# Performance work log

Hardware: AMD Instinct MI355X
Metric: run time of the kernel (lower is better)

Reference implementation:

```python
import jax, jax.numpy as jnp
from jax import lax
import numpy as np

D_MODEL = 1024
BATCH = 8
SEQ = 2048
DEPTH = 1

GRID_W = 64
CTX_LEN = 256
HEAD_DIM = 64
ATTN_Q_HEADS = 8
ATTN_KV_HEADS = 2
ATTN_GROUP = ATTN_Q_HEADS // ATTN_KV_HEADS
WINDOW = 128
ATTN_BLOCK = 128
ROPE_BASE = 10000.0
DN_HEADS = 8
DN_HEAD_DIM = 64
CONV_W = 3
CHUNK = 64
N_DIR = 2
D_FF = 4 * D_MODEL
EPS = 1e-6
NEG_INF = -1e30

ATTN_WIDTH = ATTN_Q_HEADS * HEAD_DIM
KV_WIDTH = ATTN_KV_HEADS * HEAD_DIM
DN_WIDTH = DN_HEADS * DN_HEAD_DIM
IN_SPLITS = (ATTN_WIDTH, KV_WIDTH, KV_WIDTH, DN_WIDTH, DN_WIDTH, DN_WIDTH, DN_WIDTH,
             N_DIR * DN_HEADS, N_DIR * DN_HEADS, D_MODEL, D_MODEL)
IN_WIDTH = 4 * DN_WIDTH + ATTN_WIDTH + 2 * KV_WIDTH + 2 * N_DIR * DN_HEADS + 2 * D_MODEL


def rms_norm(x, g):
    xf = x.astype(jnp.float32)
    return xf * lax.rsqrt(jnp.mean(xf * xf, axis=-1, keepdims=True) + EPS) * g.astype(jnp.float32)


def l2_normalize(x):
    return x * lax.rsqrt(jnp.sum(x * x, axis=-1, keepdims=True) + EPS)


def split_cols(p):
    offsets = [int(o) for o in np.cumsum(IN_SPLITS)[:-1]]
    return jnp.split(p, offsets, axis=-1)


def axial_rope(x, row, col):
    half = HEAD_DIM // 2
    n_freq = half // 2
    freqs = ROPE_BASE ** (-jnp.arange(n_freq, dtype=jnp.float32) / n_freq)

    def rot(xh, pos):
        ang = pos.astype(jnp.float32)[:, None] * freqs
        cos = jnp.cos(ang)[None, :, None, :]
        sin = jnp.sin(ang)[None, :, None, :]
        x1, x2 = xh[..., :n_freq], xh[..., n_freq:]
        return jnp.concatenate([x1 * cos - x2 * sin, x1 * sin + x2 * cos], axis=-1)

    return jnp.concatenate([rot(x[..., :half], row), rot(x[..., half:], col)], axis=-1)


def centred_short_conv(x, w):
    pad = CONV_W // 2
    T = x.shape[1]
    xp = jnp.pad(x, ((0, 0), (pad, CONV_W - 1 - pad), (0, 0)))
    y = sum(xp[:, tap:tap + T] * w[tap] for tap in range(CONV_W))
    return jax.nn.silu(y)


def gated_delta_chunked(q, k, v, g_log, beta, s0):
    B, T, H, dk = q.shape
    n = T // CHUNK

    def chunks(a):
        return jnp.moveaxis(a.reshape((B, n, CHUNK, H) + a.shape[3:]), 3, 1)

    qc, kc, vc = chunks(q), chunks(k), chunks(v)
    gc, bc = chunks(g_log), chunks(beta)
    G = jnp.cumsum(gc, axis=-1)
    idx = jnp.arange(CHUNK)
    strict = idx[:, None] > idx[None, :]
    incl = idx[:, None] >= idx[None, :]
    diff = G[..., :, None] - G[..., None, :]
    dec_strict = jnp.where(strict, jnp.exp(jnp.where(strict, diff, 0.0)), 0.0)
    dec_incl = jnp.where(incl, jnp.exp(jnp.where(incl, diff, 0.0)), 0.0)
    kk = jnp.einsum('bhnid,bhnjd->bhnij', kc, kc)
    t_mat = jnp.eye(CHUNK, dtype=jnp.float32) + bc[..., :, None] * dec_strict * kk
    eG = jnp.exp(G)
    w_mat = lax.linalg.triangular_solve(t_mat, (bc * eG)[..., None] * kc, left_side=True, lower=True,
                                        unit_diagonal=True)
    u_v = lax.linalg.triangular_solve(t_mat, bc[..., None] * vc, left_side=True, lower=True,
                                      unit_diagonal=True)
    intra = dec_incl * jnp.einsum('bhnid,bhnjd->bhnij', qc, kc)
    q_dec = eG[..., None] * qc
    g_last = G[..., -1]
    k_tail = jnp.exp(g_last[..., None] - G)[..., None] * kc

    def step(S, xs):
        w_c, uv_c, qd_c, intra_c, kt_c, gl_c = xs
        u = uv_c - jnp.einsum('bhck,bhkv->bhcv', w_c, S)
        o = jnp.einsum('bhck,bhkv->bhcv', qd_c, S) + jnp.einsum('bhij,bhjv->bhiv', intra_c, u)
        S = jnp.exp(gl_c)[..., None, None] * S + jnp.einsum('bhck,bhcv->bhkv', kt_c, u)
        return S, o

    xs = tuple(jnp.moveaxis(a, 2, 0) for a in (w_mat, u_v, q_dec, intra, k_tail, g_last))
    s_final, o = lax.scan(step, s0, xs)
    o = jnp.transpose(o, (1, 0, 3, 2, 4)).reshape(B, T, H, v.shape[-1])
    return o, s_final


def bidir_delta(q, k, v, g, beta, s0_f, s0_b):
    o_f, s_f = gated_delta_chunked(q, k, v, g[:, :, 0], beta[:, :, 0], s0_f)
    flip = lambda a: jnp.flip(a, axis=1)
    o_b, s_b = gated_delta_chunked(flip(q), flip(k), flip(v), flip(g[:, :, 1]), flip(beta[:, :, 1]), s0_b)
    return o_f + flip(o_b), s_f, s_b


def window_ctx_attention(q, k, v, k_ctx, v_ctx, sink):
    B, S = q.shape[:2]
    L = k_ctx.shape[1]
    nb = S // ATTN_BLOCK
    qb = q.reshape(B, nb, ATTN_BLOCK, ATTN_KV_HEADS, ATTN_GROUP, HEAD_DIM)

    def band(a):
        ap = jnp.pad(a, ((0, 0), (ATTN_BLOCK, ATTN_BLOCK), (0, 0), (0, 0)))
        ap = ap.reshape(B, nb + 2, ATTN_BLOCK, ATTN_KV_HEADS, HEAD_DIM)
        return jnp.concatenate([ap[:, :-2], ap[:, 1:-1], ap[:, 2:]], axis=2)

    kb, vb = band(k), band(v)
    blk = jnp.arange(nb)[:, None, None]
    qpos = blk * ATTN_BLOCK + jnp.arange(ATTN_BLOCK)[None, :, None]
    kpos = (blk - 1) * ATTN_BLOCK + jnp.arange(3 * ATTN_BLOCK)[None, None, :]
    valid = (jnp.abs(qpos - kpos) <= WINDOW) & (kpos >= 0) & (kpos < S)
    scale = HEAD_DIM ** -0.5
    s_loc = jnp.einsum('bnqgrd,bnkgd->bngrqk', qb, kb) * scale
    s_loc = jnp.where(valid[None, :, None, None], s_loc, NEG_INF)
    s_ctx = jnp.einsum('bnqgrd,bkgd->bngrqk', qb, k_ctx) * scale
    s_sink = jnp.broadcast_to(sink.reshape(ATTN_KV_HEADS, ATTN_GROUP)[None, None, :, :, None, None],
                              s_loc.shape[:-1] + (1,))
    p = jax.nn.softmax(jnp.concatenate([s_loc, s_ctx, s_sink], axis=-1).astype(jnp.float32), axis=-1)
    n_loc = 3 * ATTN_BLOCK
    o = (jnp.einsum('bngrqk,bnkgd->bnqgrd', p[..., :n_loc], vb)
         + jnp.einsum('bngrqk,bkgd->bnqgrd', p[..., n_loc:n_loc + L], v_ctx))
    return o.reshape(B, S, ATTN_WIDTH)


def ctx_self_attention(q, k, v, sink):
    B, L = q.shape[:2]
    qg = q.reshape(B, L, ATTN_KV_HEADS, ATTN_GROUP, HEAD_DIM)
    s = jnp.einsum('bqgrd,bkgd->bgrqk', qg, k) * HEAD_DIM ** -0.5
    s_sink = jnp.broadcast_to(sink.reshape(ATTN_KV_HEADS, ATTN_GROUP)[None, :, :, None, None], s.shape[:-1] + (1,))
    p = jax.nn.softmax(jnp.concatenate([s, s_sink], axis=-1).astype(jnp.float32), axis=-1)
    o = jnp.einsum('bgrqk,bkgd->bqgrd', p[..., :L], v)
    return o.reshape(B, L, ATTN_WIDTH)


def trunk_layer(x, ctx, c, c_ctx, w_ada, b_ada, g_norm1, w_in, q_norm_g, k_norm_g, attn_sink, conv_w,
                a_log, dt_bias, dn_norm_g, w_br_attn, w_br_dn, w_out, g_norm2, w_mlp1, w_mlp2, update_ctx):
    B, S = x.shape[:2]
    L = ctx.shape[1]
    rows = S // GRID_W
    row = jnp.broadcast_to(jnp.arange(rows)[:, None], (rows, GRID_W)).reshape(-1)
    col = jnp.broadcast_to(jnp.arange(GRID_W)[None, :], (rows, GRID_W)).reshape(-1)

    mod = jax.nn.silu(c.astype(jnp.float32)) @ w_ada + b_ada
    mod_c = jax.nn.silu(c_ctx.astype(jnp.float32)) @ w_ada + b_ada
    sh1, sc1, gt1, sh2, sc2, gt2 = [m[:, None] for m in jnp.split(mod, 6, axis=-1)]
    csh1, csc1, cgt1, csh2, csc2, cgt2 = jnp.split(mod_c, 6, axis=-1)

    h = rms_norm(x, g_norm1) * (1.0 + sc1) + sh1
    hc = rms_norm(ctx, g_norm1) * (1.0 + csc1) + csh1
    aq, ak, av, dq, dk, dv, dz, da, db, ga, gd = split_cols(h @ w_in)
    caq, cak, cav, cdq, cdk, cdv, cdz, cda, cdb, cga, cgd = split_cols(hc @ w_in)

    def heads(a, n_heads):
        return a.reshape(a.shape[0], a.shape[1], n_heads, HEAD_DIM)

    q_a = axial_rope(rms_norm(heads(aq, ATTN_Q_HEADS), q_norm_g), row, col)
    k_a = axial_rope(rms_norm(heads(ak, ATTN_KV_HEADS), k_norm_g), row, col)
    v_a = heads(av, ATTN_KV_HEADS)
    k_ac = rms_norm(heads(cak, ATTN_KV_HEADS), k_norm_g)
    v_ac = heads(cav, ATTN_KV_HEADS)
    y_attn = window_ctx_attention(q_a, k_a, v_a, k_ac, v_ac, attn_sink)

    def dn_inputs(pq, pk, pv, pa, pb):
        qkv = centred_short_conv(jnp.concatenate([pq, pk, pv], axis=-1), conv_w)
        q_d, k_d, v_d = jnp.split(qkv, 3, axis=-1)
        q_d = l2_normalize(heads(q_d, DN_HEADS)) * DN_HEAD_DIM ** -0.5
        k_d = l2_normalize(heads(k_d, DN_HEADS))
        v_d = heads(v_d, DN_HEADS)
        T = pq.shape[1]
        beta = jax.nn.sigmoid(pb.reshape(pb.shape[0], T, N_DIR, DN_HEADS))
        g = -jnp.exp(a_log) * jax.nn.softplus(pa.reshape(pa.shape[0], T, N_DIR, DN_HEADS) + dt_bias)
        return q_d, k_d, v_d, g, beta

    s_zero = jnp.zeros((B, DN_HEADS, DN_HEAD_DIM, DN_HEAD_DIM), jnp.float32)
    o_dc, s_cf, s_cb = bidir_delta(*dn_inputs(cdq, cdk, cdv, cda, cdb), s_zero, s_zero)
    o_dl, _, _ = bidir_delta(*dn_inputs(dq, dk, dv, da, db), s_cf, s_cb)

    def merge(y_a, o_d, z, gate_a, gate_d):
        y_d = (rms_norm(o_d, dn_norm_g) * jax.nn.silu(heads(z, DN_HEADS))).reshape(z.shape)
        y = jax.nn.sigmoid(gate_a) * (y_a @ w_br_attn) + jax.nn.sigmoid(gate_d) * (y_d @ w_br_dn)
        return y @ w_out

    def mlp(s, shift, scale_m):
        hm = rms_norm(s, g_norm2) * (1.0 + scale_m) + shift
        return jnp.square(jax.nn.relu(hm @ w_mlp1)) @ w_mlp2

    x_new = x.astype(jnp.float32) + gt1 * merge(y_attn, o_dl, dz, ga, gd)
    x_new = x_new + gt2 * mlp(x_new, sh2, sc2)

    if update_ctx:
        q_ac = rms_norm(heads(caq, ATTN_Q_HEADS), q_norm_g)
        y_attn_c = ctx_self_attention(q_ac, k_ac, v_ac, attn_sink)
        ctx = ctx.astype(jnp.float32) + cgt1 * merge(y_attn_c, o_dc, cdz, cga, cgd)
        ctx = ctx + cgt2 * mlp(ctx, csh2, csc2)
    return x_new, ctx


def setup_inputs(seed: int = 0) -> dict:
    key = jax.random.key(seed)
    ks = jax.random.split(key, 24)
    f32 = jnp.float32
    nrm = lambda k, shape, s: jax.random.normal(k, shape, f32) * s
    dt = jnp.exp(jax.random.uniform(ks[12], (DEPTH, N_DIR, DN_HEADS), f32, np.log(1e-3), np.log(1e-1)))
    return {
        "x": nrm(ks[0], (BATCH, SEQ, D_MODEL), 1.0),
        "c": nrm(ks[1], (BATCH, D_MODEL), 1.0),
        "ctx": nrm(ks[2], (BATCH, CTX_LEN, D_MODEL), 1.0),
        "c_ctx": nrm(ks[3], (D_MODEL,), 1.0),
        "w_ada": nrm(ks[4], (DEPTH, D_MODEL, 6 * D_MODEL), 0.5 * D_MODEL ** -0.5),
        "b_ada": nrm(ks[5], (DEPTH, 6 * D_MODEL), 0.02),
        "g_norm1": 1.0 + nrm(ks[6], (DEPTH, D_MODEL), 0.1),
        "w_in": nrm(ks[7], (DEPTH, D_MODEL, IN_WIDTH), D_MODEL ** -0.5),
# ... rest of the reference not shown
```

## Files before the change

### kernel.hip

```cpp
#include <hip/hip_runtime.h>
#include <hip/hip_cooperative_groups.h>
#include <cstdio>
#include <cstdint>
namespace cg = cooperative_groups;

namespace pg8 {
#define PG8_LAS __attribute__((address_space(3)))
typedef unsigned short bf16_t;
typedef short bf16x8 __attribute__((ext_vector_type(8)));
typedef float f32x4 __attribute__((ext_vector_type(4)));
typedef unsigned u32x4 __attribute__((ext_vector_type(4)));
constexpr int BM = 256, BK = 64, HALF = 128, HTB = HALF * BK * 2  , STAGE_BYTES = 8 * HTB, NXCD = 8, WGM = 8;

__host__ __device__ __forceinline__ int lds_byte(int r, int c) { const int st = (r >> 4) * 2 + (c >> 5), rr = r & 15, cc = c & 31, ob = rr * 64 + cc * 2; return st * 1024 + (ob ^ (((ob >> 9) & 1) << 5)); }
__host__ __device__ __forceinline__ void stage_rc(int b, int& R, int& C) { const int st = b / 1024, sb = b % 1024, swz = sb ^ (((sb >> 9) & 1) << 5); R = (st >> 1) * 16 + swz / 64; C = (st & 1) * 32 + (swz % 64) / 2; }
__host__ __device__ __forceinline__ int perm32(int rho) { const int n = rho >> 4, i = rho & 15; return 8 * (i >> 2) + 4 * n + (i & 3); }

struct Unit { int pm, pn; };
struct Gemm { const bf16_t* A; const bf16_t* Bt; int M, N, K; int nt = 0, jt = 0; size_t ja = 0, jb = 0; };


typedef unsigned u32x2 __attribute__((ext_vector_type(2)));
typedef short s16x4 __attribute__((ext_vector_type(4)));
__device__ __forceinline__ unsigned pk2(float a, float b) { typedef __bf16 bv2 __attribute__((ext_vector_type(2))); bv2 v; v[0] = (__bf16)a; v[1] = (__bf16)b; return __builtin_bit_cast(unsigned, v); }
__device__ __forceinline__ float lo16(unsigned u) { return __uint_as_float(u << 16); }
__device__ __forceinline__ float hi16(unsigned u) { return __uint_as_float(u & 0xffff0000u); }
__device__ __forceinline__ float bf2f(bf16_t v) { return __uint_as_float(((unsigned)v) << 16); }

__device__ __forceinline__ void map_static(int L, int nwg, int nN, int& pm, int& pn) {
    const int q = nwg / NXCD, xcd = L % NXCD, off = L / NXCD, wgid = xcd * q + off;
    const int nig = WGM * nN, gid = wgid / nig; pm = gid * WGM + ((wgid % nig) % WGM); pn = (wgid % nig) / WGM;
}
struct SchedStd {
    int nN, nwg, G, c;
    __device__ __forceinline__ bool next(int i, Unit& u) const { const long L = (long)i * G + c; if (L >= nwg) return false; map_static((int)L, nwg, nN, u.pm, u.pn); return true; }
    __device__ __forceinline__ void a_ready(const Unit&) const {}
    __device__ __forceinline__ void done(const Unit&) const {}
};
struct SchedIn {
    int G, c;
    __device__ __forceinline__ bool next(int i, Unit& u) const {
        const long L = (long)i * G + c; if (L >= 1256) return false;
        if (L < 1216) map_static((int)L, 1216, 19, u.pm, u.pn);
        else { const int Lc = (int)L - 1216, t = Lc >> 3; u.pm = 64 + (Lc & 7); u.pn = t == 0 ? 2 : t + 4; }
        return true;
    }
    __device__ __forceinline__ void a_ready(const Unit&) const {}
    __device__ __forceinline__ void done(const Unit&) const {}
};
struct SchedBr {
    int G, c;
    __device__ __forceinline__ bool next(int i, Unit& u) const {
        const long L = (long)(i >> 1) * G + c; if (L >= 256) return false; const int br = i & 1; int pm, pn; map_static((int)L, 256, 4, pm, pn);
        u.pm = pm + 64 * br; u.pn = pn + 4 * br; return true;
    }
    __device__ __forceinline__ void a_ready(const Unit&) const {}
    __device__ __forceinline__ void done(const Unit&) const {}
};

struct EpiP { bf16_t* AQ; bf16_t* AKV; bf16_t* DQKV; bf16_t* DZ; bf16_t* GATES; bf16_t* Y; float* AB; const float* x; const float* mod; float* out; bf16_t* ACT; const float* g2; bf16_t* H2; float* rowsq; const float* bias; };
template <int MODE> struct Epi {
    static constexpr bool PERM = true, AFTER_DRAIN = false, HAS_MID = (MODE == 1);
    EpiP p;
    __device__ __forceinline__ void operator()(const f32x4 (&acc)[2][2][4][2], const Unit& u, int wr, int wc, int fr, int fq) const {
        if (MODE == 0) {
            const int pn = u.pn; const int row0 = u.pm * BM + wr * 64 + fr;
            if (pn >= 11) {
                const int colg = (pn - 11) * 128 + wc * 32 + 8 * fq;
#pragma unroll
                for (int ai = 0; ai < 2; ++ai)
#pragma unroll
                    for (int m = 0; m < 4; ++m) { bf16_t* rp = p.GATES + (size_t)(row0 + ai * HALF + m * 16) * 2048 + colg; f32x4 rr[2], sd[2];
#pragma unroll
                        for (int n = 0; n < 2; ++n)
#pragma unroll
                            for (int j = 0; j < 4; ++j) { const float ga = fminf(fmaxf(acc[ai][0][m][n][j], -30.f), 30.f), gd = fminf(fmaxf(acc[ai][1][m][n][j], -30.f), 30.f);
                                const float ea = 1.0f + __expf(-ga), ed = 1.0f + __expf(-gd), ia = __builtin_amdgcn_rcpf(ea); rr[n][j] = ed * ia; sd[n][j] = __builtin_amdgcn_rcpf(ed); }
                        u32x4 w; w.x = pk2(rr[0][0], rr[0][1]); w.y = pk2(rr[0][2], rr[0][3]); w.z = pk2(rr[1][0], rr[1][1]); w.w = pk2(rr[1][2], rr[1][3]); *(u32x4*)rp = w;
                        w.x = pk2(sd[0][0], sd[0][1]); w.y = pk2(sd[0][2], sd[0][3]); w.z = pk2(sd[1][0], sd[1][1]); w.w = pk2(sd[1][2], sd[1][3]); *(u32x4*)(rp + 1024) = w; }
                return;
            }
            bf16_t* base; int ld, cofs;
            if (pn < 2) { base = p.AQ; ld = 512; cofs = 0; } else if (pn == 2) { base = p.AKV; ld = 256; cofs = 512; } else if (pn < 9) { base = p.DQKV; ld = 1536; cofs = 768; }
            else { base = p.DZ; ld = 512; cofs = 2304; }
            const int colt = pn * BM - cofs + wc * 32 + 8 * fq;
#pragma unroll
            for (int ai = 0; ai < 2; ++ai)
#pragma unroll
                for (int m = 0; m < 4; ++m) { bf16_t* rp = base + (size_t)(row0 + ai * HALF + m * 16) * ld + colt;
#pragma unroll
                    for (int bj = 0; bj < 2; ++bj) { const f32x4 v0 = acc[ai][bj][m][0], v1 = acc[ai][bj][m][1];
                        u32x4 w; w.x = pk2(v0[0], v0[1]); w.y = pk2(v0[2], v0[3]); w.z = pk2(v1[0], v1[1]); w.w = pk2(v1[2], v1[3]); *(u32x4*)(rp + bj * HALF) = w; } }
        } else if (MODE == 1) {
            const int row0 = u.pm * BM + wr * 64 + fr, col0 = u.pn * BM + wc * 32 + 8 * fq;
#pragma unroll
            for (int ai = 0; ai < 2; ++ai)
#pragma unroll
                for (int m = 0; m < 4; ++m) { const size_t r = (size_t)(row0 + ai * HALF + m * 16); const bf16_t* gp = p.GATES + r * 2048 + 1024 + col0; bf16_t* yp = p.Y + r * 1024 + col0;
#pragma unroll
                    for (int bj = 0; bj < 2; ++bj) { const f32x4 a0 = acc[ai][bj][m][0], a1 = acc[ai][bj][m][1]; const u32x4 g = *(const u32x4*)(gp + bj * HALF);
                        u32x4 w; w.x = pk2(lo16(g.x) * a0[0], hi16(g.x) * a0[1]); w.y = pk2(lo16(g.y) * a0[2], hi16(g.y) * a0[3]); w.z = pk2(lo16(g.z) * a1[0], hi16(g.z) * a1[1]); w.w = pk2(lo16(g.w) * a1[2], hi16(g.w) * a1[3]);
                        *(u32x4*)(yp + bj * HALF) = w; } }
        } else if (MODE == 2) {
            const int row0 = u.pm * BM + wr * 64 + fr, col0 = u.pn * BM + wc * 32 + 8 * fq; const float* mb = p.mod + (size_t)(u.pm >> 3) * 6144 + col0;
            f32x4 gv[2][2], hv[2][2];
#pragma unroll
            for (int bj = 0; bj < 2; ++bj)
#pragma unroll
                for (int n = 0; n < 2; ++n) { gv[bj][n] = *(const f32x4*)(mb + 2048 + bj * HALF + n * 4); hv[bj][n] = *(const f32x4*)(p.g2 + col0 + bj * HALF + n * 4) * (*(const f32x4*)(mb + 4096 + bj * HALF + n * 4) + 1.0f); }
#pragma unroll
            for (int ai = 0; ai < 2; ++ai)
#pragma unroll
                for (int m = 0; m < 4; ++m) { const int row = row0 + ai * HALF + m * 16; const size_t off = (size_t)row * 1024 + col0; float ss = 0.f;
#pragma unroll
                    for (int bj = 0; bj < 2; ++bj) { f32x4 a2[2];
#pragma unroll
                        for (int n = 0; n < 2; ++n) { const f32x4 b = *(const f32x4*)(p.x + off + bj * HALF + n * 4); const f32x4 x1 = b + gv[bj][n] * acc[ai][bj][m][n];
                            *(f32x4*)(p.out + off + bj * HALF + n * 4) = x1; ss += x1[0] * x1[0] + x1[1] * x1[1] + x1[2] * x1[2] + x1[3] * x1[3]; a2[n] = x1 * hv[bj][n]; }
                        u32x4 w; w.x = pk2(a2[0][0], a2[0][1]); w.y = pk2(a2[0][2], a2[0][3]); w.z = pk2(a2[1][0], a2[1][1]); w.w = pk2(a2[1][2], a2[1][3]); *(u32x4*)(p.H2 + off + bj * HALF) = w; }
                    ss += __shfl_xor(ss, 16); ss += __shfl_xor(ss, 32); if (fq == 0) atomicAdd(p.rowsq + row, ss); }
        } else if (MODE == 4) {
            const int row0 = u.pm * BM + wr * 64 + fr, col0 = u.pn * BM + wc * 32 + 8 * fq; const float* gt = p.mod + (size_t)(u.pm >> 3) * 6144 + 5120 + col0;
            f32x4 gv[2][2];
#pragma unroll
            for (int bj = 0; bj < 2; ++bj)
#pragma unroll
                for (int n = 0; n < 2; ++n) gv[bj][n] = *(const f32x4*)(gt + bj * HALF + n * 4);
#pragma unroll
            for (int ai = 0; ai < 2; ++ai)
#pragma unroll
                for (int m = 0; m < 4; ++m) { const size_t off = (size_t)(row0 + ai * HALF + m * 16) * 1024 + col0;
#pragma unroll
                    for (int bj = 0; bj < 2; ++bj)
#pragma unroll
                        for (int n = 0; n < 2; ++n) { const f32x4 b = *(const f32x4*)(p.out + off + bj * HALF + n * 4);
                            *(f32x4*)(p.out + off + bj * HALF + n * 4) = b + gv[bj][n] * acc[ai][bj][m][n]; } }
        } else {
            const int row0 = u.pm * BM + wr * 64 + fr, col0 = u.pn * BM + wc * 32 + 8 * fq; const float* bp = p.bias + (size_t)(u.pm >> 3) * 4096 + col0;
            f32x4 bv[2][2];
#pragma unroll
            for (int bj = 0; bj < 2; ++bj)
#pragma unroll
                for (int n = 0; n < 2; ++n) bv[bj][n] = *(const f32x4*)(bp + bj * HALF + n * 4);
#pragma unroll
            for (int ai = 0; ai < 2; ++ai)
#pragma unroll
                for (int m = 0; m < 4; ++m) { const int row = row0 + ai * HALF + m * 16; bf16_t* rp = p.ACT + (size_t)row * 4096 + col0; const float rstd = rsqrtf(p.rowsq[row] * (1.0f / 1024.0f) + 1e-6f);
#pragma unroll
                    for (int bj = 0; bj < 2; ++bj) { f32x4 v0 = acc[ai][bj][m][0] * rstd + bv[bj][0], v1 = acc[ai][bj][m][1] * rstd + bv[bj][1];
#pragma unroll
                        for (int j = 0; j < 4; ++j) { const float t0 = fmaxf(v0[j], 0.f), t1 = fmaxf(v1[j], 0.f); v0[j] = t0 * t0; v1[j] = t1 * t1; }
                        u32x4 w; w.x = pk2(v0[0], v0[1]); w.y = pk2(v0[2], v0[3]); w.z = pk2(v1[0], v1[1]); w.w = pk2(v1[2], v1[3]); *(u32x4*)(rp + bj * HALF) = w; } }
        }
    }
    __device__ __forceinline__ void mid(f32x4 (&acc)[2][2][4][2], const Unit& u, int wr, int wc, int fr, int fq) const {
        const int row0 = u.pm * BM + wr * 64 + fr, col0 = u.pn * BM + wc * 32 + 8 * fq;
        const bf16_t* gp = p.GATES + (size_t)row0 * 2048 + col0;
#pragma unroll
        for (int ai = 0; ai < 2; ++ai)
#pragma unroll
            for (int m = 0; m < 4; ++m) { asm volatile("" : "+v"(gp));
#pragma unroll
                for (int bj = 0; bj < 2; ++bj) { const u32x4 g = *(const u32x4*)(gp + bj * HALF);
                    acc[ai][bj][m][0][0] *= lo16(g.x); acc[ai][bj][m][0][1] *= hi16(g.x); acc[ai][bj][m][0][2] *= lo16(g.y); acc[ai][bj][m][0][3] *= hi16(g.y);
                    acc[ai][bj][m][1][0] *= lo16(g.z); acc[ai][bj][m][1][1] *= hi16(g.z); acc[ai][bj][m][1][2] *= lo16(g.w); acc[ai][bj][m][1][3] *= hi16(g.w); }
                gp += (m == 3 ? (HALF - 48) : 16) * 2048;
                if (m == 1 || m == 3) asm volatile("" ::: "memory"); }
    }
};

template <class Epi, class Sched, bool ALIGN_EPI = false, bool SP2 = false>
__device__ __forceinline__ void gemm_phase(PG8_LAS unsigned char* lds, const Gemm g, const Sched& S, const Epi& E) {
    int tid_ = threadIdx.x; asm volatile("" : "+v"(tid_)); const int tid = tid_, wid = __builtin_amdgcn_readfirstlane(tid >> 6), lane = tid & 63, wr = wid >> 2, wc = wid & 3, fr = lane & 15, fq = lane >> 4;
    const int K = g.K, nt = g.nt ? g.nt : K / BK;
    unsigned voffA[2], voffB[2];
#pragma unroll
    for (int i = 0; i < 2; ++i) { int R, C; stage_rc(tid * 16 + i * 8192, R, C); const int Rb = Epi::PERM ? ((R & ~31) + perm32(R & 31)) : R;
        voffA[i] = (unsigned)(R * K + C) * 2u; voffB[i] = (unsigned)(Rb * K + C) * 2u; }
    const size_t kstep = (size_t)(BK * 2);
    const size_t hstep = (size_t)HALF * K * 2;
    const size_t tstep = 2 * hstep;
    const unsigned ldsw = (unsigned)wid * 1024u;
    const int aoff = lds_byte(wr * 64 + fr, fq * 8), boff = lds_byte(wc * 32 + fr, fq * 8);
#define PG8_SA(b, h) (((b) * 2 + (h)) * HTB)
#define PG8_SB(b, h) ((4 + (b) * 2 + (h)) * HTB)
#define PG8_STAGE(bufoff, gbase, voff) do { _Pragma("unroll") for (int _i = 0; _i < 2; ++_i) \
        __builtin_amdgcn_global_load_lds((const unsigned*)((const char*)(gbase) + (voff)[_i]), (PG8_LAS unsigned*)(lds + (bufoff) + ldsw + _i * 8192), 16, 0, 0); } while (0)
#define PG8_LDA(dst, b, h) do { _Pragma("unroll") for (int m = 0; m < 4; ++m) _Pragma("unroll") for (int k = 0; k < 2; ++k) dst[m][k] = *(const PG8_LAS bf16x8*)(lds + PG8_SA(b, h) + aoff + m * 2048 + k * 1024); } while (0)
#define PG8_LDB(dst, b, h) do { _Pragma("unroll") for (int n = 0; n < 2; ++n) _Pragma("unroll") for (int k = 0; k < 2; ++k) dst[n][k] = *(const PG8_LAS bf16x8*)(lds + PG8_SB(b, h) + boff + n * 2048 + k * 1024); } while (0)
#define PG8_MMA(ai, bj, At, Bt) do { __builtin_amdgcn_s_setprio(1); _Pragma("unroll") for (int m = 0; m < 4; ++m) _Pragma("unroll") for (int n = 0; n < 2; ++n) _Pragma("unroll") for (int k = 0; k < 2; ++k) \
        acc[ai][bj][m][n] = __builtin_amdgcn_mfma_f32_16x16x32_bf16(Bt[n][k], At[m][k], acc[ai][bj][m][n], 0, 0, 0); __builtin_amdgcn_s_setprio(0); } while (0)
#define PG8_WAIT_V(n) asm volatile("s_waitcnt vmcnt(" #n ")" ::: "memory")
#define PG8_WAIT_L(n) asm volatile("s_waitcnt lgkmcnt(" #n ")" ::: "memory")
#define PG8_BAR __builtin_amdgcn_s_barrier()
#define PG8_SCHED __builtin_amdgcn_sched_barrier(0)
    Unit cur, nxt; int ui = 0;
    if (!S.next(0, cur)) return;
    f32x4 acc[2][2][4][2];
#pragma unroll
    for (int a = 0; a < 2; ++a)
#pragma unroll
        for (int b = 0; b < 2; ++b)
#pragma unroll
            for (int m = 0; m < 4; ++m)
#pragma unroll
                for (int n = 0; n < 2; ++n) acc[a][b][m][n] = (f32x4){0.f, 0.f, 0.f, 0.f};
    bf16x8 At[4][2], B0[2][2], B1[2][2];
    const char* cA = (const char*)g.A + (size_t)cur.pm * tstep; const char* cB = (const char*)g.Bt + (size_t)cur.pn * tstep;
    S.a_ready(cur);
    if constexpr (SP2) {
        PG8_STAGE(PG8_SB(0, 0), cB, voffB); PG8_STAGE(PG8_SB(0, 1), cB + hstep, voffB); PG8_STAGE(PG8_SA(0, 0), cA, voffA); PG8_STAGE(PG8_SA(0, 1), cA + hstep, voffA);
        if (wr == 1) PG8_BAR;
        PG8_WAIT_V(2); PG8_BAR;
        PG8_STAGE(PG8_SB(1, 0), cB + kstep, voffB); PG8_STAGE(PG8_SA(1, 0), cA + kstep, voffA); PG8_STAGE(PG8_SB(1, 1), cB + hstep + kstep, voffB);
        PG8_WAIT_V(6); PG8_BAR;
    } else {
        PG8_STAGE(PG8_SB(0, 0), cB, voffB); PG8_STAGE(PG8_SA(0, 0), cA, voffA); PG8_STAGE(PG8_SB(0, 1), cB + hstep, voffB); PG8_STAGE(PG8_SA(0, 1), cA + hstep, voffA);
        if (wr == 1) PG8_BAR;
        PG8_WAIT_V(4); PG8_BAR;
        PG8_STAGE(PG8_SB(1, 0), cB + kstep, voffB); PG8_STAGE(PG8_SA(1, 0), cA + kstep, voffA); PG8_STAGE(PG8_SB(1, 1), cB + hstep + kstep, voffB);
        PG8_WAIT_V(6); PG8_BAR;
    }
    for (;;) {
        const bool has_next = S.next(ui + 1, nxt);
        const char* nA = has_next ? (const char*)g.A + (size_t)nxt.pm * tstep : cA; const char* nB = has_next ? (const char*)g.Bt + (size_t)nxt.pn * tstep : cB;
        for (int t = 0; t < nt; t += 2) {
            const bool last = (t == nt - 2);
            const size_t j1a = (g.jt && t + 1 >= g.jt) ? g.ja : 0, j2a = (g.jt && t + 2 >= g.jt) ? g.ja : 0, j2b = (g.jt && t + 2 >= g.jt) ? g.jb : 0;
            const char* a1 = cA + (size_t)(t + 1) * kstep + j1a;
            const char* a2 = last ? nA : cA + (size_t)(t + 2) * kstep + j2a; const char* b2 = last ? nB : cB + (size_t)(t + 2) * kstep + j2b;
            if constexpr (Epi::HAS_MID) { if (g.jt && t == g.jt) E.mid(acc, cur, wr, wc, fr, fq); }
            const char* a3 = a2 + kstep; const char* b3 = b2 + kstep;
            if (last && has_next) S.a_ready(nxt);
            if constexpr (SP2) {
            PG8_LDB(B0, 0, 0); PG8_LDB(B1, 0, 1); PG8_SCHED; PG8_LDA(At, 0, 0); PG8_STAGE(PG8_SA(1, 1), a1 + hstep, voffA);
            PG8_WAIT_V(8); PG8_WAIT_L(0); PG8_BAR; PG8_MMA(0, 0, At, B0); PG8_MMA(0, 1, At, B1); PG8_BAR; PG8_SCHED;
            PG8_LDA(At, 0, 1); PG8_STAGE(PG8_SB(0, 0), b2, voffB); PG8_STAGE(PG8_SB(0, 1), b2 + hstep, voffB); PG8_STAGE(PG8_SA(0, 0), a2, voffA);
            PG8_WAIT_V(8); PG8_WAIT_L(0); PG8_BAR; PG8_MMA(1, 0, At, B0); PG8_MMA(1, 1, At, B1); PG8_BAR; PG8_SCHED;
            PG8_LDB(B0, 1, 0); PG8_LDB(B1, 1, 1); PG8_SCHED; PG8_LDA(At, 1, 0); PG8_STAGE(PG8_SA(0, 1), a2 + hstep, voffA);
            PG8_WAIT_V(8); PG8_WAIT_L(0); PG8_BAR; PG8_MMA(0, 0, At, B0); PG8_MMA(0, 1, At, B1); PG8_BAR; PG8_SCHED;
            PG8_LDA(At, 1, 1); PG8_STAGE(PG8_SB(1, 0), b3, voffB); PG8_STAGE(PG8_SB(1, 1), b3 + hstep, voffB); PG8_STAGE(PG8_SA(1, 0), a3, voffA);
            PG8_WAIT_V(8); PG8_WAIT_L(0); PG8_BAR; PG8_MMA(1, 0, At, B0); PG8_MMA(1, 1, At, B1); PG8_BAR; PG8_SCHED;
            } else {
            PG8_LDB(B0, 0, 0); PG8_SCHED; PG8_LDA(At, 0, 0); PG8_STAGE(PG8_SA(1, 1), a1 + hstep, voffA);
            PG8_WAIT_L(8); PG8_BAR; PG8_WAIT_L(0); PG8_MMA(0, 0, At, B0); PG8_BAR; PG8_SCHED;
            PG8_LDB(B1, 0, 1); PG8_STAGE(PG8_SB(0, 0), b2, voffB);
            PG8_BAR; PG8_WAIT_L(0); PG8_MMA(0, 1, At, B1); PG8_BAR;
            PG8_LDA(At, 0, 1); PG8_STAGE(PG8_SA(0, 0), a2, voffA);
            PG8_BAR; PG8_WAIT_L(0); PG8_MMA(1, 0, At, B0); PG8_BAR; PG8_SCHED;
            PG8_STAGE(PG8_SB(0, 1), b2 + hstep, voffB);
            PG8_WAIT_V(6); PG8_BAR; PG8_MMA(1, 1, At, B1); PG8_BAR;
            PG8_LDB(B0, 1, 0); PG8_SCHED; PG8_LDA(At, 1, 0); PG8_STAGE(PG8_SA(0, 1), a2 + hstep, voffA);
            PG8_WAIT_L(8); PG8_BAR; PG8_WAIT_L(0); PG8_MMA(0, 0, At, B0); PG8_BAR; PG8_SCHED;
            PG8_LDB(B1, 1, 1); PG8_STAGE(PG8_SB(1, 0), b3, voffB);
            PG8_BAR; PG8_WAIT_L(0); PG8_MMA(0, 1, At, B1); PG8_BAR;
            PG8_LDA(At, 1, 1); PG8_STAGE(PG8_SA(1, 0), a3, voffA);
            PG8_BAR; PG8_WAIT_L(0); PG8_MMA(1, 0, At, B0); PG8_BAR; PG8_SCHED;
            PG8_STAGE(PG8_SB(1, 1), b3 + hstep, voffB);
            PG8_WAIT_V(6); PG8_BAR; PG8_MMA(1, 1, At, B1); PG8_BAR;
            }
        }
        if constexpr (ALIGN_EPI) { if (wr == 0) PG8_BAR; }
        if constexpr (!Epi::AFTER_DRAIN) { E(acc, cur, wr, wc, fr, fq); S.done(cur); }
        if (!has_next) break;
#pragma unroll
        for (int a = 0; a < 2; ++a)
#pragma unroll
            for (int b = 0; b < 2; ++b)
#pragma unroll
                for (int m = 0; m < 4; ++m)
#pragma unroll
                    for (int n = 0; n < 2; ++n) acc[a][b][m][n] = (f32x4){0.f, 0.f, 0.f, 0.f};
        cur = nxt; cA = nA; cB = nB; ++ui;
        if constexpr (ALIGN_EPI) { if (wr == 1) PG8_BAR; }
    }
    PG8_WAIT_V(0);
    if constexpr (!ALIGN_EPI) { if (wr == 0) PG8_BAR; }
    PG8_BAR;
    if constexpr (Epi::AFTER_DRAIN) { E.fused(acc, cur, wr, wc, fr, fq, lds, wid, lane); S.done(cur); }
#undef PG8_SA
#undef PG8_SB
#undef PG8_STAGE
#undef PG8_LDA
#undef PG8_LDB
#undef PG8_MMA
#undef PG8_WAIT_V
#undef PG8_WAIT_L
#undef PG8_BAR
#undef PG8_SCHED
}
}

namespace mk {
using pg8::bf16_t; using pg8::bf16x8; using pg8::f32x4; using pg8::u32x4; using pg8::u32x2; using pg8::s16x4; using pg8::pk2; using pg8::lo16; using pg8::hi16; using pg8::bf2f;
#define DI __device__ __forceinline__
#define MFMA16(a, b, c) __builtin_amdgcn_mfma_f32_16x16x32_bf16((a), (b), (c), 0, 0, 0)
constexpr int NT = 512;
#ifndef GEMM_SP2
#define GEMM_SP2 true
#endif
#ifndef GEMM_ALIGN
#define GEMM_ALIGN true
#endif
constexpr size_t MiB = (size_t)1 << 20;
constexpr size_t WS_CTL = 0, WS_MOD = 65536, WS_TAB = 512 * 1024, WS_AB = 1 * MiB, WS_AQ = 4 * MiB, WS_AKV = 20 * MiB, WS_DQKV = 29 * MiB, WS_DZ = 83 * MiB, WS_WIN = 99 * MiB, WS_H = 109 * MiB,
                 WS_PREP = 99 * MiB, WS_SC = 243 * MiB, WS_YD = 20 * MiB, WS_OF = 36 * MiB, WS_OB = 52 * MiB, WS_WBR = 76 * MiB, WS_WOUT = 78 * MiB, WS_WM1 = 68 * MiB, WS_WM2 = 247 * MiB,

                 WS_Y = 119 * MiB, WS_H2 = 4 * MiB, WS_ROWSQ = 320 * 1024, WS_BIAS = 384 * 1024, WS_ACT = 119 * MiB, WS_END = 255 * MiB;
constexpr int LDS_BYTES = 131072 + 1024 + 18432;
constexpr float LOG2E = 1.4426950408889634f;

struct Params { const float* in[21]; float* out; unsigned char* ws; };

DI bf16x8 pack8(const f32x4 a, const f32x4 b) { u32x4 r; r.x = pk2(a[0], a[1]); r.y = pk2(a[2], a[3]); r.z = pk2(b[0], b[1]); r.w = pk2(b[2], b[3]); return __builtin_bit_cast(bf16x8, r); }
DI bf16x8 pack8r(const f32x4 a, const f32x4 b) { u32x4 r; r.x = pk2(a[3], a[2]); r.y = pk2(a[1], a[0]); r.z = pk2(b[3], b[2]); r.w = pk2(b[1], b[0]); return __builtin_bit_cast(bf16x8, r); }
DI bf16_t f2bf(float v) { return (bf16_t)(pk2(v, 0.f) & 0xffffu); }
DI float silu(float v) { return v / (1.0f + __expf(-v)); }
#define LBAR() asm volatile("s_waitcnt lgkmcnt(0)\n\ts_barrier" ::: "memory")

struct ConvT { const float* src; bf16_t* dst; int ldsrc, ldk, k0, n0, mode; };
DI void conv_load(const ConvT& c, int tid, float (&r)[16]) {
#pragma unroll
    for (int i = 0; i < 16; ++i) { const int e = tid + NT * i, kk = e >> 7, nn = e & 127, n = c.n0 + nn; int sc = n;
        if (c.mode == 1) { if (n >= 2816 && n < 4864) { const int t = n - 2816, gt = t >> 8, j = t & 255; sc = j < 128 ? 2848 + 128 * gt + j : 3872 + 128 * gt + (j - 128); } else sc = n < 2816 ? n : (n < 4896 ? n - 2048 : -1); }
        r[i] = sc >= 0 ? c.src[(size_t)(c.k0 + kk) * c.ldsrc + sc] : 0.f; }
}
#define CONV_TILES(first, stride, ntiles, DEC, tile, HOOK) do { int tid_ = threadIdx.x; asm volatile("" : "+v"(tid_)); const int ctid = tid_; float cr[16]; int ct = (first); \
    if (ct < (ntiles)) { const ConvT c0 = DEC(ct); conv_load(c0, ctid, cr); } \
    for (; ct < (ntiles); ct += (stride)) { const ConvT cc = DEC(ct); \
        _Pragma("unroll") for (int i = 0; i < 16; ++i) { const int e = ctid + NT * i; (tile)[(e >> 7) * 129 + (e & 127)] = cr[i]; } \
        LBAR(); \
        if (ct + (stride) < (ntiles)) { const ConvT cn = DEC(ct + (stride)); conv_load(cn, ctid, cr); } \
        HOOK(cc, ct, ctid, tile); \
        { const int nn = ctid >> 2, ks = (ctid & 3) * 16; const float* t = (tile) + ks * 129 + nn; u32x4 w0, w1; \
          w0.x = pk2(t[0], t[129]); w0.y = pk2(t[258], t[387]); w0.z = pk2(t[516], t[645]); w0.w = pk2(t[774], t[903]); \
          w1.x = pk2(t[1032], t[1161]); w1.y = pk2(t[1290], t[1419]); w1.z = pk2(t[1548], t[1677]); w1.w = pk2(t[1806], t[1935]); \
          bf16_t* d = cc.dst + (size_t)(cc.n0 + nn) * cc.ldk + cc.k0 + ks; *(u32x4*)d = w0; *(u32x4*)(d + 8) = w1; } \
        LBAR(); } } while (0)
#define NO_HOOK(cc, ct, ctid, tile) do {} while (0)
#define BIAS_HOOK(cc, ct, ctid, tile) do { if ((ct) >= 256 && (ct) < 768) { const int hb_ = __builtin_amdgcn_readfirstlane((ctid) >> 6), hn_ = (ctid) & 63; const float* sh_ = (const float*)(P.ws + WS_MOD) + (size_t)hb_ * 6144 + 3072 + (cc).k0; float ps0_ = 0.f, ps1_ = 0.f; \
        _Pragma("unroll 16") for (int kk_ = 0; kk_ < 64; ++kk_) { const float sv_ = sh_[kk_]; ps0_ += (tile)[kk_ * 129 + hn_] * sv_; ps1_ += (tile)[kk_ * 129 + 64 + hn_] * sv_; } \
        float* bp_ = (float*)(P.ws + WS_BIAS) + hb_ * 4096 + (cc).n0 + hn_; atomicAdd(bp_, ps0_); atomicAdd(bp_ + 64, ps1_); } } while (0)
DI ConvT dec_win(const Params& P, int t) { ConvT c; c.src = P.in[7]; c.dst = (bf16_t*)(P.ws + WS_WIN); c.ldsrc = 4896; c.ldk = 1024; c.k0 = (t & 15) * 64; c.n0 = (t >> 4) * 128; c.mode = 1; return c; }
DI ConvT dec_rest(const Params& P, int t) { ConvT c; c.mode = 0;
    if (t < 128) { const int br = t >> 6, tt = t & 63; c.src = P.in[15 + br]; c.dst = (bf16_t*)(P.ws + WS_WBR) + (size_t)br * 1024 * 512; c.ldsrc = 1024; c.ldk = 512; c.k0 = (tt & 7) * 64; c.n0 = (tt >> 3) * 128; }
    else if (t < 256) { const int tt = t - 128; c.src = P.in[17]; c.dst = (bf16_t*)(P.ws + WS_WOUT); c.ldsrc = 1024; c.ldk = 1024; c.k0 = (tt & 15) * 64; c.n0 = (tt >> 4) * 128; }
    else if (t < 768) { const int tt = t - 256; c.src = P.in[19]; c.dst = (bf16_t*)(P.ws + WS_WM1); c.ldsrc = 4096; c.ldk = 1024; c.k0 = (tt & 15) * 64; c.n0 = (tt >> 4) * 128; }
    else { const int tt = t - 768; c.src = P.in[20]; c.dst = (bf16_t*)(P.ws + WS_WM2); c.ldsrc = 1024; c.ldk = 4096; c.k0 = (tt & 63) * 64; c.n0 = (tt >> 6) * 128; }
    return c; }
DI void mod_item(const Params& P, int item, float* sil) {
    const int tid = threadIdx.x, ns = item % 12, ksl = item / 12;
    if (tid < 144) { const int r = tid >> 4, kk = tid & 15; const float v = r < 8 ? P.in[1][r * 1024 + ksl * 16 + kk] : P.in[3][ksl * 16 + kk]; sil[tid] = v / (1.0f + expf(-v)); }
    const int n = ns * 512 + tid; const float* w = P.in[4] + (size_t)(ksl * 16) * 6144 + n; float wv[16];
#pragma unroll
    for (int kk = 0; kk < 16; ++kk) wv[kk] = w[(size_t)kk * 6144];
    __syncthreads();
    float acc[9];
#pragma unroll
    for (int r = 0; r < 9; ++r) acc[r] = 0.f;
#pragma unroll
    for (int kk = 0; kk < 16; ++kk)
#pragma unroll
        for (int r = 0; r < 9; ++r) acc[r] += sil[r * 16 + kk] * wv[kk];
    float* mod = (float*)(P.ws + WS_MOD); const float bias = ksl == 0 ? P.in[5][n] : 0.f;
#pragma unroll
    for (int r = 0; r < 9; ++r) atomicAdd(mod + r * 6144 + n, acc[r] + bias);
    __syncthreads();
}

DI void modnorm_rows(const float* src_lat, const float* src_ctx, int nrows, const float* g, const float* mod, int sh_off, int sc_off, bf16_t* dst) {
    const int wave = threadIdx.x >> 6, lane = threadIdx.x & 63; const int stride = gridDim.x * 8;
    int row = blockIdx.x * 8 + wave; f32x4 v[4];
    if (row < nrows) { const float* src = row < 16384 ? src_lat + (size_t)row * 1024 : src_ctx + (size_t)(row - 16384) * 1024;
#pragma unroll
        for (int j = 0; j < 4; ++j) v[j] = *(const f32x4*)(src + j * 256 + lane * 4); }
    for (; row < nrows; row += stride) {
        const int nrow = row + stride; f32x4 vn[4];
#pragma unroll
        for (int j = 0; j < 4; ++j) vn[j] = v[j];
        if (nrow < nrows) { const float* src = nrow < 16384 ? src_lat + (size_t)nrow * 1024 : src_ctx + (size_t)(nrow - 16384) * 1024;
#pragma unroll
            for (int j = 0; j < 4; ++j) vn[j] = *(const f32x4*)(src + j * 256 + lane * 4); }
        const float* mr = mod + (size_t)(row < 16384 ? (row >> 11) : 8) * 6144; float ss = 0.f;
#pragma unroll
        for (int j = 0; j < 4; ++j) ss += v[j][0] * v[j][0] + v[j][1] * v[j][1] + v[j][2] * v[j][2] + v[j][3] * v[j][3];
#pragma unroll
        for (int off = 32; off >= 1; off >>= 1) ss += __shfl_xor(ss, off);
        const float rstd = rsqrtf(ss * (1.0f / 1024.0f) + 1e-6f);
#pragma unroll
        for (int j = 0; j < 4; ++j) { const int col = j * 256 + lane * 4; const f32x4 gg = *(const f32x4*)(g + col), sc = *(const f32x4*)(mr + sc_off + col), sh = *(const f32x4*)(mr + sh_off + col);
            const f32x4 hh = v[j] * rstd * gg * (sc + 1.0f) + sh; u32x2 w; w.x = pk2(hh[0], hh[1]); w.y = pk2(hh[2], hh[3]); *(u32x2*)(dst + (size_t)row * 1024 + col) = w; }
// ... 416 lines not shown
        const unsigned old = xb_add(&bar[XB_XSUB(b.x)], 1u);
        const unsigned gen = old / nloc;
        if (old + 1u == (gen + 1u) * nloc) {
            __builtin_amdgcn_fence(__ATOMIC_RELEASE, "agent");
            asm volatile("s_waitcnt vmcnt(0)" ::: "memory");
            const unsigned og = xb_add(&bar[XB_TOP], 1u);
            const unsigned tg = og / nx;
            if (og + 1u == (tg + 1u) * nx) xb_add(&bar[XB_TOPGEN], 1u);
            else XB_SPIN(xb_ld(&bar[XB_TOPGEN]) == tg, bar);
            __builtin_amdgcn_fence(__ATOMIC_ACQUIRE, "agent");
            xb_add(&bar[XB_XGEN(b.x)], 1u);
            asm volatile("s_waitcnt vmcnt(0)" ::: "memory");
        } else {
            XB_SPIN(xb_ld(&bar[XB_XGEN(b.x)]) == gen, bar);
            __builtin_amdgcn_fence(__ATOMIC_ACQUIRE, "agent");
            asm volatile("s_waitcnt vmcnt(0)" ::: "memory");
        }
    }
    __syncthreads();
}

__global__ void __launch_bounds__(NT) fwd(Params P) {
    extern __shared__ __attribute__((aligned(16))) unsigned char lds[];
    cg::grid_group grid = cg::this_grid();
    const int tid = threadIdx.x, bid = blockIdx.x, G = gridDim.x;
    unsigned char* ws = P.ws;
    volatile int* sItem = (volatile int*)(lds + 131072);
    if (tid < 8) ((volatile LASB unsigned*)(lds + 131072 + 16))[tid] = 0u;
    __syncthreads();
    XcdBarrier xbar = xcd_barrier_post((unsigned*)(ws + 4096), (volatile LASB unsigned*)(lds + 131072 + 16));
    if (P.ws == nullptr) grid.sync();
#define GRID_SYNC() xcd_barrier(xbar)
    pg8::EpiP ep; ep.AQ = (bf16_t*)(ws + WS_AQ); ep.AKV = (bf16_t*)(ws + WS_AKV); ep.DQKV = (bf16_t*)(ws + WS_DQKV); ep.DZ = (bf16_t*)(ws + WS_DZ); ep.GATES = (bf16_t*)P.out; ep.Y = (bf16_t*)(ws + WS_Y);
    ep.AB = (float*)(ws + WS_AB); ep.x = P.in[0]; ep.mod = (const float*)(ws + WS_MOD); ep.out = P.out; ep.ACT = (bf16_t*)(ws + WS_ACT); ep.g2 = P.in[18]; ep.H2 = (bf16_t*)(ws + WS_H2); ep.rowsq = (float*)(ws + WS_ROWSQ); ep.bias = (const float*)(ws + WS_BIAS);
    PG8_LAS unsigned char* glds = (PG8_LAS unsigned char*)lds;

#ifdef PROBE_SYNC
    for (int i = 0; i < PROBE_SYNC; ++i) GRID_SYNC();
#endif
    { float* tile = (float*)lds;
#ifndef NO_P0
      for (int it = bid; it < 768; it += G) mod_item(P, it, tile);
#define DEC_WIN(t) dec_win(P, (t))
      __syncthreads(); CONV_TILES(bid, G, 624, DEC_WIN, tile, NO_HOOK);
      const int gt = bid * NT + tid; if (gt < 1024) { const int pos = gt >> 4, f = gt & 15; const float ang = (float)pos * powf(10000.0f, -(float)f / 16.0f); float* TAB = (float*)(ws + WS_TAB); TAB[2 * gt] = cosf(ang); TAB[2 * gt + 1] = sinf(ang); }
#endif
    }
    GRID_SYNC();
#ifndef NO_P1
#ifdef PROBE_P1
    for (int rep = 0; rep < PROBE_P1; ++rep)
#endif
    modnorm_rows(P.in[0], P.in[2], 18432, P.in[6], (const float*)(ws + WS_MOD), 0, 1024, (bf16_t*)(ws + WS_H));
#endif
    GRID_SYNC();
#ifndef NO_P2
#ifdef PROBE_G1
    for (int rep = 0; rep < PROBE_G1; ++rep)
#endif
    { pg8::Gemm g{(const bf16_t*)(ws + WS_H), (const bf16_t*)(ws + WS_WIN), 18432, 4864, 1024}; pg8::SchedIn S{G, bid}; pg8::Epi<0> E{ep}; pg8::gemm_phase<pg8::Epi<0>, pg8::SchedIn, GEMM_ALIGN, GEMM_SP2>(glds, g, S, E); }
    { dadb_stage(P, lds); __syncthreads();
    for (int task = (tid >> 6) * G + bid; task < 1152; task += G * 8) dadb_task(P, task, tid & 63, lds); }
#endif
    GRID_SYNC();
#ifndef NO_P4A
#ifdef PROBE_PREP
    for (int rep = 0; rep < PROBE_PREP; ++rep)
#endif
    prep_phase(P, lds);
#endif
#ifndef NO_P4B
    qk_normrope(P);
#endif
    GRID_SYNC();
#ifndef NO_P5A
#ifdef PROBE_SCAN
    for (int rep = 0; rep < PROBE_SCAN; ++rep)
#endif
    if (bid < 128) scan_block(P, bid, lds);
#endif
#ifndef NO_P5B
    attn_phase(P, lds, (unsigned*)(ws + WS_CTL), sItem);
#endif
    { float* tile = (float*)lds;
#define DEC_REST(t) dec_rest(P, (t))
      __syncthreads(); CONV_TILES(bid, G, 1280, DEC_REST, tile, BIAS_HOOK); }
    GRID_SYNC();
#ifndef NO_P6
#ifdef PROBE_EW
    for (int rep = 0; rep < PROBE_EW; ++rep) {
#else
    {
#endif
    combine_yd(P);
    }
#endif
    GRID_SYNC();
#ifndef NO_P7
#ifdef PROBE_G23
    for (int rep = 0; rep < PROBE_G23; ++rep)
#endif
    { pg8::Gemm g{(const bf16_t*)(ws + WS_AQ), (const bf16_t*)(ws + WS_WBR), 16384, 1024, 512, 16, 8, (size_t)16 * MiB - 1024, (size_t)1024 * 512 * 2 - 1024}; pg8::SchedStd S{4, 256, G, bid}; pg8::Epi<1> E{ep}; pg8::gemm_phase<pg8::Epi<1>, pg8::SchedStd, GEMM_ALIGN, GEMM_SP2>(glds, g, S, E); }
#endif
    GRID_SYNC();
#ifndef NO_P8
#ifdef PROBE_G23
    for (int rep = 0; rep < PROBE_G23; ++rep)
#endif
    { pg8::Gemm g{(const bf16_t*)(ws + WS_Y), (const bf16_t*)(ws + WS_WOUT), 16384, 1024, 1024}; pg8::SchedStd S{4, 256, G, bid}; pg8::Epi<2> E{ep}; pg8::gemm_phase<pg8::Epi<2>, pg8::SchedStd, GEMM_ALIGN, GEMM_SP2>(glds, g, S, E); }
#endif
    GRID_SYNC();
#ifndef NO_P10
#ifdef PROBE_G4
    for (int rep = 0; rep < PROBE_G4; ++rep)
#endif
    { pg8::Gemm g{(const bf16_t*)(ws + WS_H2), (const bf16_t*)(ws + WS_WM1), 16384, 4096, 1024}; pg8::SchedStd S{16, 1024, G, bid}; pg8::Epi<3> E{ep}; pg8::gemm_phase<pg8::Epi<3>, pg8::SchedStd, GEMM_ALIGN, GEMM_SP2>(glds, g, S, E); }
#endif
    GRID_SYNC();
#ifndef NO_P11
    { pg8::Gemm g{(const bf16_t*)(ws + WS_ACT), (const bf16_t*)(ws + WS_WM2), 16384, 1024, 4096}; pg8::SchedStd S{4, 256, G, bid}; pg8::Epi<4> E{ep}; pg8::gemm_phase<pg8::Epi<4>, pg8::SchedStd, GEMM_ALIGN, GEMM_SP2>(glds, g, S, E); }
#endif
}
}

extern "C" void kernel_launch(void* const* d_in, const int* in_sizes, int n_in, void* d_out, int out_size, void* d_ws, size_t ws_size, hipStream_t stream) {
    static int grid = 0;
    if (grid == 0) {
        if (n_in != 21 || ws_size < mk::WS_END) { fprintf(stderr, "kernel_launch: unexpected inputs (n_in %d, ws %zu)\n", n_in, ws_size); grid = -1; return; }
        int dev = 0, cus = 0, per_cu = 0;
        hipGetDevice(&dev); hipDeviceGetAttribute(&cus, hipDeviceAttributeMultiprocessorCount, dev);
        if (hipFuncSetAttribute((const void*)mk::fwd, hipFuncAttributeMaxDynamicSharedMemorySize, mk::LDS_BYTES) != hipSuccess) { fprintf(stderr, "kernel_launch: hipFuncSetAttribute failed\n"); grid = -1; return; }
        if (hipOccupancyMaxActiveBlocksPerMultiprocessor(&per_cu, (const void*)mk::fwd, mk::NT, mk::LDS_BYTES) != hipSuccess || per_cu < 1) { fprintf(stderr, "kernel_launch: occupancy query says %d\n", per_cu); per_cu = 1; }
        (void)hipGetLastError();
        grid = cus * 1;
        if (grid % 8 != 0 || grid < 64) { fprintf(stderr, "kernel_launch: unexpected CU count %d\n", cus); }
    }
    if (grid < 0) return;
    hipMemsetAsync((char*)d_ws + mk::WS_CTL, 0, 512 * 1024, stream);
    mk::Params p{};
    for (int i = 0; i < 21; ++i) p.in[i] = (const float*)d_in[i];
    p.out = (float*)d_out; p.ws = (unsigned char*)d_ws;
    void* args[] = {&p};
    hipError_t e = hipLaunchCooperativeKernel((const void*)mk::fwd, dim3(grid), dim3(mk::NT), args, mk::LDS_BYTES, stream);
    if (e != hipSuccess) fprintf(stderr, "cooperative launch failed: %s (grid %d)\n", hipGetErrorString(e), grid);
}
```

Before: 834.5 us.

## Batch epilogue global loads ahead of compute and relocate weight-conversion buffers

In the GEMM epilogues (gate multiply, residual add, MLP-out residual, squared-ReLU) the global loads of gates, residual, output and row sums are now issued together before the arithmetic, so their memory latency overlaps instead of serialising per row. The remaining weight-conversion tiles move from after the attention phase to after combine_yd. Their workspace offsets (WBR, WOUT, WM1, WM2) move into the region freed by the prep buffers, shrinking the workspace end. This costs more registers in the epilogues and risks aliasing if the new offsets overlap live buffers.

```diff
diff --git a/kernel.hip b/kernel.hip
--- a/kernel.hip
+++ b/kernel.hip
@@ -94,13 +94,17 @@
         } else if (MODE == 1) {
             const int row0 = u.pm * BM + wr * 64 + fr, col0 = u.pn * BM + wc * 32 + 8 * fq;
 #pragma unroll
-            for (int ai = 0; ai < 2; ++ai)
-#pragma unroll
-                for (int m = 0; m < 4; ++m) { const size_t r = (size_t)(row0 + ai * HALF + m * 16); const bf16_t* gp = p.GATES + r * 2048 + 1024 + col0; bf16_t* yp = p.Y + r * 1024 + col0;
-#pragma unroll
-                    for (int bj = 0; bj < 2; ++bj) { const f32x4 a0 = acc[ai][bj][m][0], a1 = acc[ai][bj][m][1]; const u32x4 g = *(const u32x4*)(gp + bj * HALF);
-                        u32x4 w; w.x = pk2(lo16(g.x) * a0[0], hi16(g.x) * a0[1]); w.y = pk2(lo16(g.y) * a0[2], hi16(g.y) * a0[3]); w.z = pk2(lo16(g.z) * a1[0], hi16(g.z) * a1[1]); w.w = pk2(lo16(g.w) * a1[2], hi16(g.w) * a1[3]);
-                        *(u32x4*)(yp + bj * HALF) = w; } }
+            for (int ai = 0; ai < 2; ++ai) { u32x4 g[4][2];
+#pragma unroll
+                for (int m = 0; m < 4; ++m)
+#pragma unroll
+                    for (int bj = 0; bj < 2; ++bj) g[m][bj] = *(const u32x4*)(p.GATES + (size_t)(row0 + ai * HALF + m * 16) * 2048 + 1024 + col0 + bj * HALF);
+#pragma unroll
+                for (int m = 0; m < 4; ++m) { bf16_t* yp = p.Y + (size_t)(row0 + ai * HALF + m * 16) * 1024 + col0;
+#pragma unroll
+                    for (int bj = 0; bj < 2; ++bj) { const f32x4 a0 = acc[ai][bj][m][0], a1 = acc[ai][bj][m][1]; const u32x4 gg = g[m][bj];
+                        u32x4 w; w.x = pk2(lo16(gg.x) * a0[0], hi16(gg.x) * a0[1]); w.y = pk2(lo16(gg.y) * a0[2], hi16(gg.y) * a0[3]); w.z = pk2(lo16(gg.z) * a1[0], hi16(gg.z) * a1[1]); w.w = pk2(lo16(gg.w) * a1[2], hi16(gg.w) * a1[3]);
+                        *(u32x4*)(yp + bj * HALF) = w; } } }
         } else if (MODE == 2) {
             const int row0 = u.pm * BM + wr * 64 + fr, col0 = u.pn * BM + wc * 32 + 8 * fq; const float* mb = p.mod + (size_t)(u.pm >> 3) * 6144 + col0;
             f32x4 gv[2][2], hv[2][2];
@@ -111,14 +115,22 @@
 #pragma unroll
             for (int ai = 0; ai < 2; ++ai)
 #pragma unroll
-                for (int m = 0; m < 4; ++m) { const int row = row0 + ai * HALF + m * 16; const size_t off = (size_t)row * 1024 + col0; float ss = 0.f;
-#pragma unroll
-                    for (int bj = 0; bj < 2; ++bj) { f32x4 a2[2];
-#pragma unroll
-                        for (int n = 0; n < 2; ++n) { const f32x4 b = *(const f32x4*)(p.x + off + bj * HALF + n * 4); const f32x4 x1 = b + gv[bj][n] * acc[ai][bj][m][n];
-                            *(f32x4*)(p.out + off + bj * HALF + n * 4) = x1; ss += x1[0] * x1[0] + x1[1] * x1[1] + x1[2] * x1[2] + x1[3] * x1[3]; a2[n] = x1 * hv[bj][n]; }
-                        u32x4 w; w.x = pk2(a2[0][0], a2[0][1]); w.y = pk2(a2[0][2], a2[0][3]); w.z = pk2(a2[1][0], a2[1][1]); w.w = pk2(a2[1][2], a2[1][3]); *(u32x4*)(p.H2 + off + bj * HALF) = w; }
-                    ss += __shfl_xor(ss, 16); ss += __shfl_xor(ss, 32); if (fq == 0) atomicAdd(p.rowsq + row, ss); }
+                for (int mh = 0; mh < 2; ++mh) { f32x4 xb[2][2][2];
+#pragma unroll
+                    for (int mm = 0; mm < 2; ++mm)
+#pragma unroll
+                        for (int bj = 0; bj < 2; ++bj)
+#pragma unroll
+                            for (int n = 0; n < 2; ++n) xb[mm][bj][n] = *(const f32x4*)(p.x + (size_t)(row0 + ai * HALF + (2 * mh + mm) * 16) * 1024 + col0 + bj * HALF + n * 4);
+#pragma unroll
+                    for (int mm = 0; mm < 2; ++mm) { const int m = 2 * mh + mm; const int row = row0 + ai * HALF + m * 16; const size_t off = (size_t)row * 1024 + col0; float ss = 0.f;
+#pragma unroll
+                        for (int bj = 0; bj < 2; ++bj) { f32x4 a2[2];
+#pragma unroll
+                            for (int n = 0; n < 2; ++n) { const f32x4 x1 = xb[mm][bj][n] + gv[bj][n] * acc[ai][bj][m][n];
+                                *(f32x4*)(p.out + off + bj * HALF + n * 4) = x1; ss += x1[0] * x1[0] + x1[1] * x1[1] + x1[2] * x1[2] + x1[3] * x1[3]; a2[n] = x1 * hv[bj][n]; }
+                            u32x4 w; w.x = pk2(a2[0][0], a2[0][1]); w.y = pk2(a2[0][2], a2[0][3]); w.z = pk2(a2[1][0], a2[1][1]); w.w = pk2(a2[1][2], a2[1][3]); *(u32x4*)(p.H2 + off + bj * HALF) = w; }
+                        ss += __shfl_xor(ss, 16); ss += __shfl_xor(ss, 32); if (fq == 0) atomicAdd(p.rowsq + row, ss); } }
         } else if (MODE == 4) {
             const int row0 = u.pm * BM + wr * 64 + fr, col0 = u.pn * BM + wc * 32 + 8 * fq; const float* gt = p.mod + (size_t)(u.pm >> 3) * 6144 + 5120 + col0;
             f32x4 gv[2][2];
@@ -127,14 +139,19 @@
 #pragma unroll
                 for (int n = 0; n < 2; ++n) gv[bj][n] = *(const f32x4*)(gt + bj * HALF + n * 4);
 #pragma unroll
-            for (int ai = 0; ai < 2; ++ai)
+            for (int ai = 0; ai < 2; ++ai) { f32x4 ob[4][2][2];
+#pragma unroll
+                for (int m = 0; m < 4; ++m)
+#pragma unroll
+                    for (int bj = 0; bj < 2; ++bj)
+#pragma unroll
+                        for (int n = 0; n < 2; ++n) ob[m][bj][n] = *(const f32x4*)(p.out + (size_t)(row0 + ai * HALF + m * 16) * 1024 + col0 + bj * HALF + n * 4);
 #pragma unroll
                 for (int m = 0; m < 4; ++m) { const size_t off = (size_t)(row0 + ai * HALF + m * 16) * 1024 + col0;
 #pragma unroll
                     for (int bj = 0; bj < 2; ++bj)
 #pragma unroll
-                        for (int n = 0; n < 2; ++n) { const f32x4 b = *(const f32x4*)(p.out + off + bj * HALF + n * 4);
-                            *(f32x4*)(p.out + off + bj * HALF + n * 4) = b + gv[bj][n] * acc[ai][bj][m][n]; } }
+                        for (int n = 0; n < 2; ++n) *(f32x4*)(p.out + off + bj * HALF + n * 4) = ob[m][bj][n] + gv[bj][n] * acc[ai][bj][m][n]; } }
         } else {
             const int row0 = u.pm * BM + wr * 64 + fr, col0 = u.pn * BM + wc * 32 + 8 * fq; const float* bp = p.bias + (size_t)(u.pm >> 3) * 4096 + col0;
             f32x4 bv[2][2];
@@ -142,10 +159,15 @@
             for (int bj = 0; bj < 2; ++bj)
 #pragma unroll
                 for (int n = 0; n < 2; ++n) bv[bj][n] = *(const f32x4*)(bp + bj * HALF + n * 4);
+            float rq[2][4];
 #pragma unroll
             for (int ai = 0; ai < 2; ++ai)
 #pragma unroll
-                for (int m = 0; m < 4; ++m) { const int row = row0 + ai * HALF + m * 16; bf16_t* rp = p.ACT + (size_t)row * 4096 + col0; const float rstd = rsqrtf(p.rowsq[row] * (1.0f / 1024.0f) + 1e-6f);
+                for (int m = 0; m < 4; ++m) rq[ai][m] = p.rowsq[row0 + ai * HALF + m * 16];
+#pragma unroll
+            for (int ai = 0; ai < 2; ++ai)
+#pragma unroll
+                for (int m = 0; m < 4; ++m) { const int row = row0 + ai * HALF + m * 16; bf16_t* rp = p.ACT + (size_t)row * 4096 + col0; const float rstd = rsqrtf(rq[ai][m] * (1.0f / 1024.0f) + 1e-6f);
 #pragma unroll
                     for (int bj = 0; bj < 2; ++bj) { f32x4 v0 = acc[ai][bj][m][0] * rstd + bv[bj][0], v1 = acc[ai][bj][m][1] * rstd + bv[bj][1];
 #pragma unroll
@@ -304,9 +326,8 @@
 #endif
 constexpr size_t MiB = (size_t)1 << 20;
 constexpr size_t WS_CTL = 0, WS_MOD = 65536, WS_TAB = 512 * 1024, WS_AB = 1 * MiB, WS_AQ = 4 * MiB, WS_AKV = 20 * MiB, WS_DQKV = 29 * MiB, WS_DZ = 83 * MiB, WS_WIN = 99 * MiB, WS_H = 109 * MiB,
-                 WS_PREP = 99 * MiB, WS_SC = 243 * MiB, WS_YD = 20 * MiB, WS_OF = 36 * MiB, WS_OB = 52 * MiB, WS_WBR = 76 * MiB, WS_WOUT = 78 * MiB, WS_WM1 = 68 * MiB, WS_WM2 = 247 * MiB,
-
-                 WS_Y = 119 * MiB, WS_H2 = 4 * MiB, WS_ROWSQ = 320 * 1024, WS_BIAS = 384 * 1024, WS_ACT = 119 * MiB, WS_END = 255 * MiB;
+                 WS_PREP = 99 * MiB, WS_SC = 243 * MiB, WS_YD = 20 * MiB, WS_OF = 36 * MiB, WS_OB = 52 * MiB, WS_WBR = 99 * MiB, WS_WOUT = 101 * MiB, WS_WM1 = 103 * MiB, WS_WM2 = 111 * MiB,
+                 WS_Y = 119 * MiB, WS_H2 = 4 * MiB, WS_ROWSQ = 320 * 1024, WS_BIAS = 384 * 1024, WS_ACT = 119 * MiB, WS_END = 247 * MiB;
 constexpr int LDS_BYTES = 131072 + 1024 + 18432;
 constexpr float LOG2E = 1.4426950408889634f;
 
@@ -889,9 +910,6 @@
 #ifndef NO_P5B
     attn_phase(P, lds, (unsigned*)(ws + WS_CTL), sItem);
 #endif
-    { float* tile = (float*)lds;
-#define DEC_REST(t) dec_rest(P, (t))
-      __syncthreads(); CONV_TILES(bid, G, 1280, DEC_REST, tile, BIAS_HOOK); }
     GRID_SYNC();
 #ifndef NO_P6
 #ifdef PROBE_EW
@@ -900,6 +918,9 @@
     {
 #endif
     combine_yd(P);
+    { float* tile = (float*)lds;
+#define DEC_REST(t) dec_rest(P, (t))
+      __syncthreads(); CONV_TILES(bid, G, 1280, DEC_REST, tile, BIAS_HOOK); }
     }
 #endif
     GRID_SYNC();
```

After: 820.0 us. About the same (-1.7%).
